# Optimization experiments

Hardware: AMD Instinct MI355X
Metric: run time of the kernel (lower is better)

Reference implementation:

```python
import jax
import jax.numpy as jnp
from jax import lax

D_MODEL = 2048
BATCH = 4
SEQ = 4096
DEPTH = 2

PLE_DIM = 256
HEAD_DIM = 64
BLOCK = 128
LN_EPS = 1e-5
D_FF = 5632
NEG_BIG = -1e30
F_MIN = 1e-6

A_Q_HEADS = 8
A_KV_HEADS = 2
A_GROUP = A_Q_HEADS // A_KV_HEADS
A_WINDOW = 128
A_WIDTH = A_Q_HEADS * HEAD_DIM
A_KV_WIDTH = A_KV_HEADS * HEAD_DIM

B_GROUPS = 4
B_GROUP_DIM = 128
B_CHUNK = 128
B_WIDTH = B_GROUPS * B_GROUP_DIM

C_HEADS = 4
C_KEY_DIM = 128
C_VAL_DIM = 128
C_WIDTH = C_HEADS * C_KEY_DIM
C_CHUNK = 64

D_PATTERNS = ((128, 1), (512, 4), (2048, 16))
D_N_GROUPS = 3
D_HEADS_PER_GROUP = 4
D_GROUP_WIDTH = D_HEADS_PER_GROUP * HEAD_DIM
D_WIDTH = D_N_GROUPS * D_GROUP_WIDTH

N_SOFTMAX_HEADS = A_Q_HEADS + D_N_GROUPS * D_HEADS_PER_GROUP
N_BRANCHES = 4
IN_SIZES = (A_WIDTH, A_KV_WIDTH, A_KV_WIDTH, B_WIDTH, B_WIDTH, C_WIDTH, C_WIDTH, C_WIDTH, C_WIDTH, D_WIDTH, D_WIDTH, D_WIDTH, N_BRANCHES * D_MODEL)
IN_WIDTH = A_WIDTH + 2 * A_KV_WIDTH + 2 * B_WIDTH + 4 * C_WIDTH + 3 * D_WIDTH + N_BRANCHES * D_MODEL

F32 = jnp.float32


def split_cols(z, sizes):
    out = []
    off = 0
    for sz in sizes:
        out.append(z[..., off:off + sz])
        off += sz
    return out


def layer_norm(x, g, b, eps=LN_EPS):
    xf = x.astype(F32)
    mu = jnp.mean(xf, axis=-1, keepdims=True)
    var = jnp.mean(jnp.square(xf - mu), axis=-1, keepdims=True)
    y = (xf - mu) * lax.rsqrt(var + eps) * g.astype(F32) + b.astype(F32)
    return y.astype(x.dtype)


def rms_norm(x, g, eps=LN_EPS):
    xf = x.astype(F32)
    y = xf * lax.rsqrt(jnp.mean(jnp.square(xf), axis=-1, keepdims=True) + eps) * g.astype(F32)
    return y.astype(x.dtype)


def swiglu(x, w_gate, w_up, w_down):
    return (jax.nn.silu(x @ w_gate) * (x @ w_up)) @ w_down


def alibi_slopes(n):
    return jnp.exp2(-8.0 * jnp.arange(1, n + 1, dtype=F32) / n)


def banded_attention(q, k, v, slopes, max_dist, dist_unit, sinks=None):
    n, length, hkv, grp, dh = q.shape
    nb = length // BLOCK
    qb = q.reshape(n, nb, BLOCK, hkv, grp, dh)

    def with_prev(t):
        tb = t.reshape(n, nb, BLOCK, hkv, dh)
        prev = jnp.pad(tb[:, :-1], ((0, 0), (1, 0), (0, 0), (0, 0), (0, 0)))
        return jnp.concatenate([prev, tb], axis=2)

    kk = with_prev(k)
    vv = with_prev(v)
    s = jnp.einsum('nbqhgd,nbkhd->nbhgqk', qb, kk).astype(F32) * (dh ** -0.5)
    q_off = jnp.arange(BLOCK)[:, None]
    k_off = jnp.arange(2 * BLOCK)[None, :]
    dist = q_off + BLOCK - k_off
    blk = jnp.arange(nb)[:, None, None]
    mask = (dist >= 0) & (dist <= max_dist) & (blk * BLOCK + k_off - BLOCK >= 0)
    dist_pos = jnp.maximum(dist, 0) * dist_unit
    bias = -slopes.astype(F32)[:, :, None, None] * dist_pos.astype(F32)
    s = jnp.where(mask[None, :, None, None], s + bias[None, None], NEG_BIG)
    m = jnp.max(s, axis=-1)
    if sinks is not None:
        sk = sinks.astype(F32)[None, None, :, :, None]
        m = jnp.maximum(m, sk)
    pr = jnp.exp(s - m[..., None])
    denom = jnp.sum(pr, axis=-1)
    if sinks is not None:
        denom = denom + jnp.exp(sk - m)
    o = jnp.einsum('nbhgqk,nbkhd->nbqhgd', pr, vv.astype(F32))
    o = o * jnp.transpose(1.0 / denom, (0, 1, 4, 2, 3))[..., None]
    lse = jnp.transpose(m + jnp.log(denom), (0, 1, 4, 2, 3))
    return o.reshape(n, length, hkv, grp, dh).astype(q.dtype), lse.reshape(n, length, hkv, grp)


def dilated_mixture(q, k, v, slopes):
    b, s = q.shape[:2]
    outs = []
    lses = []
    for g, (window, dil) in enumerate(D_PATTERNS):
        sub = s // dil
        sub_pad = -(-sub // BLOCK) * BLOCK

        def to_res(t):
            t = t.reshape(b, sub, dil, D_HEADS_PER_GROUP, HEAD_DIM).transpose(0, 2, 1, 3, 4)
            t = t.reshape(b * dil, sub, D_HEADS_PER_GROUP, HEAD_DIM)
            return jnp.pad(t, ((0, 0), (0, sub_pad - sub), (0, 0), (0, 0)))

        qr = to_res(q[:, :, g])
        kr = to_res(k[:, :, g])
        vr = to_res(v[:, :, g])
        o, lse = banded_attention(qr[:, :, :, None], kr, vr, slopes[g][:, None], window // dil, dil)
        o = o[:, :sub, :, 0].reshape(b, dil, sub, D_HEADS_PER_GROUP, HEAD_DIM)
        o = o.transpose(0, 2, 1, 3, 4).reshape(b, s, D_HEADS_PER_GROUP, HEAD_DIM)
        lse = lse[:, :sub, :, 0].reshape(b, dil, sub, D_HEADS_PER_GROUP)
        lse = lse.transpose(0, 2, 1, 3).reshape(b, s, D_HEADS_PER_GROUP)
        outs.append(o)
        lses.append(lse)
    w = jax.nn.softmax(jnp.stack(lses, axis=0), axis=0)
    out = jnp.sum(w[..., None] * jnp.stack(outs, axis=0).astype(F32), axis=0)
    return out.reshape(b, s, D_GROUP_WIDTH).astype(q.dtype)


def chunked_spatial_gating(u_pre, v_pre, ln_g, ln_b, w_s, b_s):
    b, s, _ = u_pre.shape
    u = jax.nn.gelu(u_pre, approximate=False)
    v = layer_norm(jax.nn.gelu(v_pre, approximate=False), ln_g, ln_b)
    v = v.reshape(b, s // B_CHUNK, B_CHUNK, B_GROUPS, B_GROUP_DIM)
    w_causal = jnp.tril(w_s)
    mixed = jnp.einsum('gts,bnsgc->bntgc', w_causal, v) + jnp.transpose(b_s)[None, None, :, :, None]
    return u * mixed.reshape(b, s, B_WIDTH)


def hgrn2_chunk_scan(q, k, v, log_f):
    b, s, h, dk = q.shape
    dv = v.shape[-1]
    n = s // C_CHUNK

    def chunks(t):
        return t.astype(F32).reshape(b, n, C_CHUNK, h, t.shape[-1]).transpose(1, 0, 3, 2, 4)

    qc, kc, vc, gc = chunks(q), chunks(k), chunks(v), chunks(log_f)
    causal = jnp.tril(jnp.ones((C_CHUNK, C_CHUNK), dtype=bool))[:, :, None]

    def step(state, inp):
        qi, ki, vi, gi = inp
        G = jnp.cumsum(gi, axis=2)
        rel = G[:, :, :, None, :] - G[:, :, None, :, :]
        decay = jnp.where(causal, jnp.exp(jnp.minimum(rel, 0.0)), 0.0)
        scores = jnp.einsum('bhtk,bhtsk,bhsk->bhts', qi, decay, ki)
        o = jnp.einsum('bhts,bhsv->bhtv', scores, vi) + jnp.einsum('bhtk,bhkv->bhtv', qi * jnp.exp(G), state)
        g_last = G[:, :, -1:, :]
        state = state * jnp.exp(G[:, :, -1])[..., None] + jnp.einsum('bhsk,bhsv->bhkv', ki * jnp.exp(g_last - G), vi)
        return state, o

    state0 = jnp.zeros((b, h, dk, dv), F32)
    _, o = lax.scan(step, state0, (qc, kc, vc, gc))
    return o.transpose(1, 0, 3, 2, 4).reshape(b, s, h, dv)


def hgrn2(q, f_pre, i_in, og_pre, lower_bound, norm_g):
    b, s, _ = q.shape
    lb = lower_bound.astype(F32)
    z = f_pre.astype(F32)
    f = lb + (1.0 - lb) * jax.nn.sigmoid(z)
    log_f = jnp.log(jnp.maximum(f, F_MIN))
    k = (1.0 - lb) * jax.nn.sigmoid(-z)
    o = hgrn2_chunk_scan(q.reshape(b, s, C_HEADS, C_KEY_DIM), k.reshape(b, s, C_HEADS, C_KEY_DIM),
                         i_in.reshape(b, s, C_HEADS, C_VAL_DIM), log_f.reshape(b, s, C_HEADS, C_KEY_DIM))
    o = rms_norm(o, norm_g.reshape(C_HEADS, C_VAL_DIM)).reshape(b, s, C_WIDTH)
    return (o * jax.nn.sigmoid(og_pre.astype(F32))).astype(q.dtype)


def hybrid_mixer(h, w_in, sinks, gmlp_ln_g, gmlp_ln_b, gmlp_w_s, gmlp_b_s, lower_bound, hgrn_norm_g,
                 w_br_a, w_br_b, w_br_c, w_br_d, w_out):
    b, s, _ = h.shape
    z = h @ w_in
    qa, ka, va, ub, vb, qc, fc, ic, gc, qd, kd, vd, gate_logits = split_cols(z, IN_SIZES)
    slopes = alibi_slopes(N_SOFTMAX_HEADS)
    o_a, _ = banded_attention(qa.reshape(b, s, A_KV_HEADS, A_GROUP, HEAD_DIM),
                              ka.reshape(b, s, A_KV_HEADS, HEAD_DIM),
                              va.reshape(b, s, A_KV_HEADS, HEAD_DIM),
                              slopes[:A_Q_HEADS].reshape(A_KV_HEADS, A_GROUP),
                              A_WINDOW - 1, 1, sinks.reshape(A_KV_HEADS, A_GROUP))
    o_a = o_a.reshape(b, s, A_WIDTH)
    o_b = chunked_spatial_gating(ub, vb, gmlp_ln_g, gmlp_ln_b, gmlp_w_s, gmlp_b_s)
    o_c = hgrn2(qc, fc, ic, gc, lower_bound, hgrn_norm_g)
    dshape = (b, s, D_N_GROUPS, D_HEADS_PER_GROUP, HEAD_DIM)
    o_d = dilated_mixture(qd.reshape(dshape), kd.reshape(dshape), vd.reshape(dshape),
                          slopes[A_Q_HEADS:].reshape(D_N_GROUPS, D_HEADS_PER_GROUP))
    gates = jax.nn.sigmoid(gate_logits.astype(F32)).reshape(b, s, N_BRANCHES, D_MODEL)
    merged = (gates[:, :, 0] * (o_a @ w_br_a) + gates[:, :, 1] * (o_b @ w_br_b)
              + gates[:, :, 2] * (o_c @ w_br_c) + gates[:, :, 3] * (o_d @ w_br_d))
    return merged.astype(h.dtype) @ w_out


def setup_inputs(seed: int = 0) -> dict:
    key = jax.random.key(seed)
    ks = jax.random.split(key, 24)
    beta = (8.0 * DEPTH) ** -0.25

    def nrm(k, shape, scale):
        return jax.random.normal(k, shape, F32) * scale

    return {
        'x': nrm(ks[0], (BATCH, SEQ, D_MODEL), 1.0),
        'p': nrm(ks[1], (DEPTH, BATCH, SEQ, PLE_DIM), 1.0),
        'ln_g': 1.0 + nrm(ks[2], (DEPTH, 3, D_MODEL), 0.02),
        'ln_b': nrm(ks[3], (DEPTH, 3, D_MODEL), 0.02),
        'ffn_w_gate': nrm(ks[4], (DEPTH, 2, D_MODEL, D_FF), D_MODEL ** -0.5),
        'ffn_w_up': nrm(ks[5], (DEPTH, 2, D_MODEL, D_FF), D_MODEL ** -0.5),
        'ffn_w_down': nrm(ks[6], (DEPTH, 2, D_FF, D_MODEL), beta * D_FF ** -0.5),
        'w_in': nrm(ks[7], (DEPTH, D_MODEL, IN_WIDTH), D_MODEL ** -0.5),
        'attn_sinks': nrm(ks[8], (DEPTH, A_Q_HEADS), 0.5),
        'gmlp_ln_g': 1.0 + nrm(ks[9], (DEPTH, B_WIDTH), 0.02),
        'gmlp_ln_b': nrm(ks[10], (DEPTH, B_WIDTH), 0.02),
        'gmlp_w_s': nrm(ks[11], (DEPTH, B_GROUPS, B_CHUNK, B_CHUNK), B_CHUNK ** -0.5),
        'gmlp_b_s': 1.0 + nrm(ks[12], (DEPTH, B_GROUPS, B_CHUNK), 0.02),
        'hgrn_lb_logits': nrm(ks[13], (DEPTH, C_WIDTH), 0.5),
        'hgrn_norm_g': 1.0 + nrm(ks[14], (DEPTH, C_WIDTH), 0.02),
        'w_br_a': nrm(ks[15], (DEPTH, A_WIDTH, D_MODEL), A_WIDTH ** -0.5),
        'w_br_b': nrm(ks[16], (DEPTH, B_WIDTH, D_MODEL), B_WIDTH ** -0.5),
        'w_br_c': nrm(ks[17], (DEPTH, C_WIDTH, D_MODEL), C_WIDTH ** -0.5),
        'w_br_d': nrm(ks[18], (DEPTH, D_GROUP_WIDTH, D_MODEL), D_GROUP_WIDTH ** -0.5),
        'w_out': nrm(ks[19], (DEPTH, D_MODEL, D_MODEL), beta * D_MODEL ** -0.5),
        'ple_w_proj': nrm(ks[20], (DEPTH, PLE_DIM, D_MODEL), beta * PLE_DIM ** -0.5),
        'ple_w_gate': nrm(ks[21], (DEPTH, D_MODEL, D_MODEL), D_MODEL ** -0.5),
# ... rest of the reference not shown
```

## Files before the change

### kernel.hip

```cpp
#include <hip/hip_runtime.h>
#include <hip/hip_cooperative_groups.h>
#include <cstdio>
#include <cstdint>
namespace cg = cooperative_groups;

#define LAS __attribute__((address_space(3)))
typedef unsigned short bf16_t;
typedef short bf16x8 __attribute__((ext_vector_type(8)));
typedef float f32x4 __attribute__((ext_vector_type(4)));
typedef float f32x2 __attribute__((ext_vector_type(2)));
typedef unsigned u32x4 __attribute__((ext_vector_type(4)));
typedef unsigned u32x2 __attribute__((ext_vector_type(2)));

constexpr int T_ = 16384, SEQ_ = 4096, D_ = 2048, FF_ = 5632, NIN_ = 14336, NZ_ = 6144, NGT_ = 8192, NO_ = 1792, PLE_ = 256;
constexpr int ZQA = 0, ZKA = 512, ZVA = 640, ZUB = 768, ZVB = 1280, ZQC = 1792, ZFC = 2304, ZIC = 2816, ZGC = 3328, ZQD = 3840, ZKD = 4608, ZVD = 5376;
constexpr float LN_EPS = 1e-5f;
constexpr float ALPHA = 1.41421356237f;
constexpr float LOG2E = 1.44269504089f;

constexpr size_t MiB = 1u << 20;
constexpr size_t WS_CTL = 0;
constexpr size_t WS_BAR = 768 * 1024, BAR_BYTES = 16384;
constexpr size_t WS_WGU = 1 * MiB;
constexpr size_t WS_WPG = WS_WGU + 88 * MiB;
constexpr size_t WS_WD = WS_WPG + 8 * MiB;
constexpr size_t WS_WIN = WS_WD + 44 * MiB;
constexpr size_t WS_WBR = WS_WIN + 56 * MiB;
constexpr size_t WS_WOUT = WS_WBR + 7 * MiB;
constexpr size_t WS_WPP = WS_WOUT + 8 * MiB;
constexpr size_t WS_PB = WS_WPP + 1 * MiB;
constexpr size_t WS_XB = WS_PB + 16 * MiB;
constexpr size_t WS_ZH = WS_XB + 64 * MiB;
constexpr size_t WS_GATE = WS_ZH + 192 * MiB;
constexpr size_t WS_O = WS_GATE + 256 * MiB;
constexpr size_t WS_HS = WS_O + 56 * MiB;
constexpr size_t WS_DPO = WS_HS + 32 * MiB;
constexpr size_t WS_DLSE = WS_DPO + 48 * MiB;
constexpr size_t WS_DS = WS_DLSE + 1 * MiB;
constexpr size_t WS_END = WS_DS + 64 * MiB;

constexpr int LDS_BYTES = 147456;

__device__ __forceinline__ float bf2f(unsigned b) { return __uint_as_float(b << 16); }
__device__ __forceinline__ float bflo(unsigned w) { return __uint_as_float(w << 16); }
__device__ __forceinline__ float bfhi(unsigned w) { return __uint_as_float(w & 0xffff0000u); }
__device__ __forceinline__ unsigned pk2(float lo, float hi) { unsigned r; asm("v_cvt_pk_bf16_f32 %0, %1, %2" : "=v"(r) : "v"(lo), "v"(hi)); return r; }
__device__ __forceinline__ float fexp(float x) { return __builtin_amdgcn_exp2f(x * LOG2E); }
__device__ __forceinline__ float frcp(float x) { return __builtin_amdgcn_rcpf(x); }
__device__ __forceinline__ float fsigmoid(float x) { return frcp(1.0f + fexp(-x)); }
__device__ __forceinline__ float gelu_erf(float x) { return 0.5f * x * (1.0f + erff(x * 0.70710678118f)); }
__device__ __forceinline__ float gelu_fast(float v) {
    const float av = fabsf(v), t = frcp(av * 0.2316418882f + 1.0f);
    float q = t * 0.5307027145f + (-0.7265760135f); q = q * t + 0.7107068705f; q = q * t + (-0.142248368f); q = q * t + 0.127414796f; q = q * t;
    const float e = __builtin_amdgcn_exp2f((v * v) * (-0.72134752044f));
    const float m = v * (q * e);
    return v < 0.f ? m : v - m;
}
__device__ __forceinline__ float wave_sum(float v) {
#pragma unroll
    for (int o = 1; o < 64; o <<= 1) v += __shfl_xor(v, o);
    return v;
}
__device__ __forceinline__ f32x4 mfma16(bf16x8 a, bf16x8 b, f32x4 c) { return __builtin_amdgcn_mfma_f32_16x16x32_bf16(a, b, c, 0, 0, 0); }
typedef short s16x4 __attribute__((ext_vector_type(4)));
__device__ __forceinline__ u32x2 tr16(const LAS bf16_t* p) { const s16x4 r = __builtin_amdgcn_ds_read_tr16_b64_v4i16((LAS s16x4*)p); return __builtin_bit_cast(u32x2, r); }
__device__ __forceinline__ bf16x8 mk8(u32x2 a, u32x2 b) { u32x4 t = {a.x, a.y, b.x, b.y}; return __builtin_bit_cast(bf16x8, t); }

namespace pg8 {
constexpr int BM = 256, BK = 64, HALF = 128, HTB = HALF * BK * 2, STAGE_BYTES = 8 * HTB, NXCD = 8, WGM = 8;
__device__ __forceinline__ int lds_byte(int r, int c) { const int st = (r >> 4) * 2 + (c >> 5), rr = r & 15, cc = c & 31, ob = rr * 64 + cc * 2; return st * 1024 + (ob ^ (((ob >> 9) & 1) << 5)); }
__device__ __forceinline__ void stage_rc(int b, int& R, int& C) { const int st = b / 1024, sb = b % 1024, swz = sb ^ (((sb >> 9) & 1) << 5); R = (st >> 1) * 16 + swz / 64; C = (st & 1) * 32 + (swz % 64) / 2; }
__device__ __forceinline__ int perm32(int rho) { const int n = rho >> 4, i = rho & 15; return 8 * (i >> 2) + 4 * n + (i & 3); }
struct Unit { int pm, pn; };
struct Gemm { const bf16_t* A; const bf16_t* Bt; int M, N, K; };
struct StaticOrder {
    int nM, nN, nwg, G, c;
    __device__ void init(int M, int N, int G_, int c_) { nM = M / BM; nN = N / BM; nwg = nM * nN; G = G_; c = c_; }
    __device__ bool next(int i, Unit& u) const {
        const long L = (long)i * G + c; if (L >= nwg) return false;
        int wgid = (int)L; { const int q = nwg / NXCD, r = nwg % NXCD, xcd = wgid % NXCD, off = wgid / NXCD; wgid = (xcd < r ? xcd * (q + 1) : r * (q + 1) + (xcd - r) * q) + off; }
        const int nig = WGM * nN, gid = wgid / nig, fm = gid * WGM, gsz = (nM - fm) < WGM ? (nM - fm) : WGM;
        u.pm = fm + ((wgid % nig) % gsz); u.pn = (wgid % nig) / gsz; return true;
    }
};

struct EpiSwiGLU {
    static constexpr bool PERM = true, HAS_MID = false;
    bf16_t* H; bf16_t* PP;
    __device__ __forceinline__ void mid(int, f32x4 (&)[2][2][4][2], const Unit&, int, int, int, int) const {}
    __device__ __forceinline__ void operator()(const f32x4 (&acc)[2][2][4][2], const Unit& u, int wr, int wc, int fr, int fq) const {
        const int row0 = u.pm * BM + wr * 64 + fr;
        if (u.pn < 44) {
            const int col0 = u.pn * 128 + wc * 32 + 8 * fq;
#pragma unroll
            for (int ai = 0; ai < 2; ++ai)
#pragma unroll
                for (int m = 0; m < 4; ++m) {
                    bf16_t* rowp = H + (size_t)(row0 + ai * HALF + m * 16) * FF_ + col0;
                    float h[8];
#pragma unroll
                    for (int n = 0; n < 2; ++n)
#pragma unroll
                        for (int j = 0; j < 4; ++j) { const float g = acc[ai][0][m][n][j], up = acc[ai][1][m][n][j]; h[n * 4 + j] = g * fsigmoid(g) * up; }
                    u32x4 w; w.x = pk2(h[0], h[1]); w.y = pk2(h[2], h[3]); w.z = pk2(h[4], h[5]); w.w = pk2(h[6], h[7]);
                    *(u32x4*)rowp = w;
// ... 263 lines not shown
#undef PG8_SA
#undef PG8_SB
#undef PG8_STAGE
#undef PG8_LDA
#undef PG8_LDB
#undef PG8_MMA
#undef PG8_WAIT_V
#undef PG8_WAIT_L
#undef PG8_BAR
#undef PG8_SCHED
}
}

typedef __attribute__((address_space(1))) unsigned gu32;
#define XB_TMO      128
#define XB_XCNT(j)  (256  + 64 * (j))
#define XB_XSUB(j)  (1280 + 64 * (j))
#define XB_XGEN(j)  (2304 + 64 * (j))
#define XB_TOP      3328
#define XB_TOPGEN   3392
#define XCD_BAR_WORDS 3456
#define XB_SPIN_CAP (1u << 18)

__device__ __forceinline__ unsigned xb_ld(unsigned* p)              { return __hip_atomic_load(p, __ATOMIC_RELAXED, __HIP_MEMORY_SCOPE_AGENT); }
__device__ __forceinline__ unsigned xb_add(unsigned* p, unsigned v) { return __hip_atomic_fetch_add(p, v, __ATOMIC_RELAXED, __HIP_MEMORY_SCOPE_AGENT); }
__device__ __forceinline__ unsigned xb_xcc_id() { return (unsigned)__builtin_amdgcn_s_getreg((3 << 11) | 20) & 0xFu; }
#define XB_SPIN(cond, bar) do { unsigned _sp = 0; while (cond) { __builtin_amdgcn_s_sleep(1); \
    if ((++_sp & 255u) == 0u) { if (xb_ld(&(bar)[XB_TMO])) break; if (_sp > XB_SPIN_CAP) { atomicAdd(&(bar)[XB_TMO], 1u); break; } } } } while (0)

struct XcdBarrier {
    unsigned* bar; unsigned x;
    volatile LAS unsigned* st;
};

__device__ __forceinline__ XcdBarrier xcd_barrier_post(unsigned* bar, volatile LAS unsigned* st) {
    XcdBarrier b; b.bar = bar; b.x = xb_xcc_id(); b.st = st;
    if (threadIdx.x == 0) (void)xb_add(&bar[XB_XCNT(b.x)], 1u);
    return b;
}
__device__ __forceinline__ void xcd_barrier_complete(unsigned* bar, unsigned x, unsigned& nloc, unsigned& nx) {
    const unsigned G = gridDim.x * gridDim.y * gridDim.z;
    unsigned sum, cnt, mine, sp = 0u;
    for (;;) {
        sum = 0u; cnt = 0u; mine = 0u;
#pragma unroll
        for (unsigned j = 0; j < 16; ++j) { const unsigned c = xb_ld(&bar[XB_XCNT(j)]); sum += c; cnt += (c > 0u) ? 1u : 0u; mine = (j == x) ? c : mine; }
        if (sum == G) break;
        __builtin_amdgcn_s_sleep(1);
        if ((++sp & 255u) == 0u) { if (xb_ld(&bar[XB_TMO])) break; if (sp > XB_SPIN_CAP) { atomicAdd(&bar[XB_TMO], 1u); break; } }
    }
    nloc = mine > 0u ? mine : 1u; nx = cnt > 0u ? cnt : 1u;
}

__device__ __forceinline__ void xcd_barrier(const XcdBarrier& b) {
    asm volatile("s_waitcnt vmcnt(0)" ::: "memory");
    __syncthreads();
    if (threadIdx.x == 0) {
        unsigned* bar = b.bar;
        __builtin_amdgcn_s_waitcnt(0);
        unsigned nloc = b.st[0], nx = b.st[1];
        if (nloc == 0u) { xcd_barrier_complete(bar, b.x, nloc, nx); b.st[0] = nloc; b.st[1] = nx; }
        const unsigned old = xb_add(&bar[XB_XSUB(b.x)], 1u);
        const unsigned gen = old / nloc;
        if (old + 1u == (gen + 1u) * nloc) {
            __builtin_amdgcn_fence(__ATOMIC_RELEASE, "agent");
            asm volatile("s_waitcnt vmcnt(0)" ::: "memory");
            const unsigned og = xb_add(&bar[XB_TOP], 1u);
            const unsigned tg = og / nx;
            if (og + 1u == (tg + 1u) * nx) xb_add(&bar[XB_TOPGEN], 1u);
            else XB_SPIN(xb_ld(&bar[XB_TOPGEN]) == tg, bar);
            __builtin_amdgcn_fence(__ATOMIC_ACQUIRE, "agent");
            xb_add(&bar[XB_XGEN(b.x)], 1u);
            asm volatile("s_waitcnt vmcnt(0)" ::: "memory");
        } else {
            XB_SPIN(xb_ld(&bar[XB_XGEN(b.x)]) == gen, bar);
            __builtin_amdgcn_fence(__ATOMIC_ACQUIRE, "agent");
            asm volatile("s_waitcnt vmcnt(0)" ::: "memory");
        }
    }
    __syncthreads();
}


struct Args { const float* in[22]; float* out; unsigned char* ws; int ph_lo, ph_hi; };

typedef LAS unsigned long long* PTab;
__device__ __forceinline__ const float* ldptr(PTab pt, int k) {
    const unsigned long long v = pt[k];
    const unsigned lo = __builtin_amdgcn_readfirstlane((unsigned)v), hi = __builtin_amdgcn_readfirstlane((unsigned)(v >> 32));
    return (const float*)(__attribute__((address_space(1))) const float*)(((unsigned long long)hi << 32) | lo);
}

__device__ __forceinline__ int conv_row(int n, int mode, int rowoff) {
    if (mode == 0) return rowoff + n;
    if (mode == 3) { const int br = n >> 11, mc = n & 2047, q = mc >> 6, mcl = mc & 63; return rowoff + 256 * q + 128 * (br >> 1) + 32 * (mcl >> 4) + 8 * ((mcl >> 2) & 3) + 4 * (br & 1) + (mcl & 3); }
    return (n >> 7) * 256 + (n & 127) + (mode == 2 ? 128 : 0);
}
__device__ __forceinline__ void conv_mat(const float* W, int ldw, int K, int N, bf16_t* WT, int pitch, int koff, int mode, int rowoff, int gw, int ngw, int lane) {
    const int nblk = N / 64, nitems = (K / 64) * nblk;
    const int c = lane & 15, q = lane >> 4;
    f32x4 v[16];
    if (gw < nitems) { const int kb = gw / nblk, nb = gw - kb * nblk; const float* src = W + (size_t)(64 * kb + 16 * q) * ldw + 64 * nb + 4 * c;
#pragma unroll
        for (int j = 0; j < 16; ++j) v[j] = __builtin_nontemporal_load((const f32x4*)(src + (size_t)j * ldw)); }
    for (int item = gw; item < nitems; item += ngw) {
        const int kb = item / nblk, nb = item - kb * nblk, k0 = 64 * kb, n0 = 64 * nb;
        u32x4 o[8];
#pragma unroll
        for (int i = 0; i < 4; ++i) {
            o[2 * i].x = pk2(v[0][i], v[1][i]); o[2 * i].y = pk2(v[2][i], v[3][i]); o[2 * i].z = pk2(v[4][i], v[5][i]); o[2 * i].w = pk2(v[6][i], v[7][i]);
            o[2 * i + 1].x = pk2(v[8][i], v[9][i]); o[2 * i + 1].y = pk2(v[10][i], v[11][i]); o[2 * i + 1].z = pk2(v[12][i], v[13][i]); o[2 * i + 1].w = pk2(v[14][i], v[15][i]);
        }
        const int nx = item + ngw;
        if (nx < nitems) { const int kb2 = nx / nblk, nb2 = nx - kb2 * nblk; const float* src = W + (size_t)(64 * kb2 + 16 * q) * ldw + 64 * nb2 + 4 * c;
#pragma unroll
            for (int j = 0; j < 16; ++j) v[j] = __builtin_nontemporal_load((const f32x4*)(src + (size_t)j * ldw)); }
        const int rb = conv_row(n0 + 4 * c, mode, rowoff);
#pragma unroll
        for (int i = 0; i < 4; ++i) {
            bf16_t* dst = WT + (size_t)(rb + i) * pitch + koff + k0 + 16 * q;
            *(u32x4*)dst = o[2 * i]; *(u32x4*)(dst + 8) = o[2 * i + 1];
        }
    }
}

__device__ __forceinline__ void convert_phase(PTab pt, int l, LAS unsigned char* lds, int tid, int wave, int lane, int bid, int G) {
    unsigned char* ws = (unsigned char*)ldptr(pt, 23);
    const int gw = bid * 8 + wave, ngw = G * 8;
    for (int s = 0; s < 2; ++s) {
        bf16_t* wgu = (bf16_t*)(ws + WS_WGU + (size_t)s * 44 * MiB);
        conv_mat(ldptr(pt, 4) + (size_t)(l * 2 + s) * D_ * FF_, FF_, D_, FF_, wgu, D_, 0, 1, 0, gw, ngw, lane);
        conv_mat(ldptr(pt, 5) + (size_t)(l * 2 + s) * D_ * FF_, FF_, D_, FF_, wgu, D_, 0, 2, 0, gw, ngw, lane);
        conv_mat(ldptr(pt, 6) + (size_t)(l * 2 + s) * D_ * FF_, D_, FF_, D_, (bf16_t*)(ws + WS_WD + (size_t)s * 22 * MiB), FF_, 0, 0, 0, gw, ngw, lane);
    }
    conv_mat(ldptr(pt, 7) + (size_t)l * D_ * NIN_, NIN_, D_, NZ_, (bf16_t*)(ws + WS_WIN), D_, 0, 0, 0, gw, ngw, lane);
    conv_mat(ldptr(pt, 7) + (size_t)l * D_ * NIN_ + NZ_, NIN_, D_, NGT_, (bf16_t*)(ws + WS_WIN), D_, 0, 3, NZ_, gw, ngw, lane);
    conv_mat(ldptr(pt, 15) + (size_t)l * 512 * D_, D_, 512, D_, (bf16_t*)(ws + WS_WBR), NO_, 0, 0, 0, gw, ngw, lane);
    conv_mat(ldptr(pt, 16) + (size_t)l * 512 * D_, D_, 512, D_, (bf16_t*)(ws + WS_WBR), NO_, 512, 0, 0, gw, ngw, lane);
    conv_mat(ldptr(pt, 17) + (size_t)l * 512 * D_, D_, 512, D_, (bf16_t*)(ws + WS_WBR), NO_, 1024, 0, 0, gw, ngw, lane);
    conv_mat(ldptr(pt, 18) + (size_t)l * 256 * D_, D_, 256, D_, (bf16_t*)(ws + WS_WBR), NO_, 1536, 0, 0, gw, ngw, lane);
    conv_mat(ldptr(pt, 19) + (size_t)l * D_ * D_, D_, D_, D_, (bf16_t*)(ws + WS_WOUT), D_, 0, 0, 0, gw, ngw, lane);
    conv_mat(ldptr(pt, 20) + (size_t)l * PLE_ * D_, D_, PLE_, D_, (bf16_t*)(ws + WS_WPP), PLE_, 0, 0, 0, gw, ngw, lane);
    conv_mat(ldptr(pt, 21) + (size_t)l * D_ * D_, D_, D_, D_, (bf16_t*)(ws + WS_WPG), D_, 0, 0, 0, gw, ngw, lane);
    if (l == 0) {
        const size_t gt = (size_t)bid * 512 + tid, nth = (size_t)G * 512;
        const f32x4* x4 = (const f32x4*)ldptr(pt, 0); u32x2* xb = (u32x2*)(ws + WS_XB);
        for (size_t i = gt; i < (size_t)T_ * D_ / 4; i += nth) { const f32x4 v = x4[i]; u32x2 w; w.x = pk2(v[0], v[1]); w.y = pk2(v[2], v[3]); xb[i] = w; }
        const f32x4* p4 = (const f32x4*)ldptr(pt, 1); u32x2* pb = (u32x2*)(ws + WS_PB);
        for (size_t i = gt; i < (size_t)2 * T_ * PLE_ / 4; i += nth) { const f32x4 v = p4[i]; u32x2 w; w.x = pk2(v[0], v[1]); w.y = pk2(v[2], v[3]); pb[i] = w; }
    }
}

__device__ __forceinline__ void ln_phase(float* X, bf16_t* XB, const float* g, const float* b, bool final_, int wave, int lane, int bid, int G) {
    const int gw = bid * 8 + wave, ngw = G * 8;
    for (int row0 = gw; row0 < T_; row0 += 4 * ngw) {
        f32x4 v[4][8];
#pragma unroll
        for (int r = 0; r < 4; ++r) { const int row = min(row0 + r * ngw, T_ - 1); const f32x4* xr = (const f32x4*)(X + (size_t)row * D_) + lane;
#pragma unroll
            for (int j = 0; j < 8; ++j) v[r][j] = xr[64 * j]; }
        float mean[4], rstd[4];
#pragma unroll
        for (int r = 0; r < 4; ++r) { float s = 0.f;
#pragma unroll
            for (int j = 0; j < 8; ++j) s += (v[r][j][0] + v[r][j][1]) + (v[r][j][2] + v[r][j][3]);
            mean[r] = s; }
#pragma unroll
        for (int o = 1; o < 64; o <<= 1) {
#pragma unroll
            for (int r = 0; r < 4; ++r) mean[r] += __shfl_xor(mean[r], o); }
#pragma unroll
        for (int r = 0; r < 4; ++r) { mean[r] *= (1.f / D_); float s2 = 0.f;
#pragma unroll
            for (int j = 0; j < 8; ++j) { v[r][j] = v[r][j] - mean[r]; s2 += (v[r][j][0] * v[r][j][0] + v[r][j][1] * v[r][j][1]) + (v[r][j][2] * v[r][j][2] + v[r][j][3] * v[r][j][3]); }
            rstd[r] = s2; }
#pragma unroll
        for (int o = 1; o < 64; o <<= 1) {
#pragma unroll
            for (int r = 0; r < 4; ++r) rstd[r] += __shfl_xor(rstd[r], o); }
#pragma unroll
        for (int r = 0; r < 4; ++r) rstd[r] = 1.f / sqrtf(rstd[r] * (1.f / D_) + LN_EPS);
#pragma unroll
        for (int j = 0; j < 8; ++j) {
            const f32x4 gg = ((const f32x4*)g)[lane + 64 * j], bb = ((const f32x4*)b)[lane + 64 * j];
#pragma unroll
            for (int r = 0; r < 4; ++r) { const int row = row0 + r * ngw;
                if (row < T_) { const f32x4 y = v[r][j] * rstd[r] * gg + bb;
                    if (final_) ((f32x4*)(X + (size_t)row * D_))[lane + 64 * j] = y;
                    else { u32x2 w; w.x = pk2(y[0], y[1]); w.y = pk2(y[2], y[3]); ((u32x2*)(XB + (size_t)row * D_))[lane + 64 * j] = w; } } }
        }
    }
}

__device__ __forceinline__ void attn_unit(LAS unsigned char* L, const bf16_t* Z, int unit, const float* sinks, bf16_t* O, float* DPO, float* DLSE, int tid, int wave, int lane) {
    int qcol, kcol, vcol, base, blk, dil, max_dist, grp = 0, hh = 0; float slope_u, sink = 0.f; bool isA;
    if (unit < 1024) {
        isA = true; blk = unit & 31; const int head = (unit >> 5) & 7, b = unit >> 8, kvh = head >> 2;
        qcol = ZQA + head * 64; kcol = ZKA + kvh * 64; vcol = ZVA + kvh * 64; base = b * SEQ_; dil = 1; max_dist = 127;
        slope_u = __builtin_amdgcn_exp2f(-8.0f * (float)(head + 1) / 20.0f); sink = sinks[head]; hh = head;
    } else {
        isA = false; const int u2 = unit - 1024; grp = u2 >> 9; const int u3 = u2 & 511;
        dil = (grp == 0) ? 1 : (grp == 1 ? 4 : 16); const int nbk = 32 / dil;
        blk = u3 % nbk; const int r = (u3 / nbk) % dil; hh = (u3 / 32) & 3; const int b = u3 >> 7;
        qcol = ZQD + grp * 256 + hh * 64; kcol = ZKD + grp * 256 + hh * 64; vcol = ZVD + grp * 256 + hh * 64; base = b * SEQ_ + r; max_dist = 128;
        slope_u = __builtin_amdgcn_exp2f(-8.0f * (float)(8 + 4 * grp + hh + 1) / 20.0f) * (float)dil;
    }
    LAS bf16_t* Qs = (LAS bf16_t*)L;
    LAS bf16_t* Ks = Qs + 128 * 72;
    LAS bf16_t* Vs = Ks + 272 * 72;
    for (int i = tid; i < 1024; i += 512) { const int r = i >> 3, c = i & 7; const size_t tok = (size_t)(base + (blk * 128 + r) * dil);
        *(LAS u32x4*)(Qs + r * 72 + c * 8) = *(const u32x4*)(Z + tok * NZ_ + qcol + c * 8); }
    {
        u32x4 kv[5], vv[5];
#pragma unroll
        for (int it = 0; it < 5; ++it) { const int i = tid + it * 512; const int r = i >> 3, c = i & 7; const int sub = blk * 128 - 128 + r; const bool ok = (i < 2176) && (r < 256) && (sub >= 0);
            kv[it] = (u32x4){0u, 0u, 0u, 0u}; vv[it] = (u32x4){0u, 0u, 0u, 0u};
            if (ok) { const size_t tok = (size_t)(base + sub * dil); kv[it] = *(const u32x4*)(Z + tok * NZ_ + kcol + c * 8); vv[it] = *(const u32x4*)(Z + tok * NZ_ + vcol + c * 8); } }
#pragma unroll
        for (int it = 0; it < 5; ++it) { const int i = tid + it * 512; const int r = i >> 3, c = i & 7;
            if (i < 2176) {
                *(LAS u32x4*)(Ks + r * 72 + c * 8) = kv[it];
                *(LAS u32x4*)(Vs + r * 72 + c * 8) = vv[it]; } }
    }
    __syncthreads();
    const int q0 = wave * 16, qi = lane & 15, g = lane >> 4;
    bf16x8 bq[2];
#pragma unroll
    for (int ks = 0; ks < 2; ++ks) bq[ks] = *(const LAS bf16x8*)(Qs + (q0 + qi) * 72 + ks * 32 + g * 8);
    f32x4 st[10];
#pragma unroll
    for (int i = 0; i < 10; ++i) { f32x4 acc = {0.f, 0.f, 0.f, 0.f};
#pragma unroll
        for (int ks = 0; ks < 2; ++ks) { const bf16x8 ak = *(const LAS bf16x8*)(Ks + ((wave + i) * 16 + qi) * 72 + ks * 32 + g * 8); acc = mfma16(ak, bq[ks], acc); }
        st[i] = acc; }
    float mx = -3.0e38f;
    const int q = q0 + qi;
#pragma unroll
    for (int i = 0; i < 10; ++i)
// ... 206 lines not shown
        for (int i = 0; i < 8; ++i) vw[i] = vraw[2 * i] | (vraw[2 * i + 1] << 16);
        *(LAS u32x4*)(vt + k * 72 + 16 * qtr) = (u32x4){vw[0], vw[1], vw[2], vw[3]}; *(LAS u32x4*)(vt + k * 72 + 16 * qtr + 8) = (u32x4){vw[4], vw[5], vw[6], vw[7]};
    }
    __syncthreads();
    const int qi = lane & 15, g = lane >> 4, tt = wave & 3, vh = wave >> 2;
    const bf16_t* hs = HS + (size_t)unit * 16384;
    bf16x8 ahs[4][4];
#pragma unroll
    for (int ks = 0; ks < 4; ++ks)
#pragma unroll
        for (int v_ = 0; v_ < 4; ++v_) ahs[ks][v_] = *(const bf16x8*)(hs + (16 * (4 * vh + v_) + qi) * 128 + ks * 32 + g * 8);
    unsigned graw[8][2];
#pragma unroll
    for (int r = 0; r < 8; ++r) { const size_t tok = (size_t)(tok0 + 8 * wave + r); graw[r][0] = Z[tok * NZ_ + ZGC + h * 128 + lane]; graw[r][1] = Z[tok * NZ_ + ZGC + h * 128 + 64 + lane]; }
    f32x4 sc[4];
#pragma unroll
    for (int st = 0; st < 4; ++st) { sc[st] = (f32x4){0.f, 0.f, 0.f, 0.f};
        if (st <= tt) {
#pragma unroll
            for (int ks = 0; ks < 4; ++ks) { const int ro = (ks * 32 + 8 * g + (qi >> 2)) * 72 + 4 * (qi & 3);
                const bf16x8 a = mk8(tr16(kT + ro + 16 * st), tr16(kT + ro + 4 * 72 + 16 * st)), b = mk8(tr16(qT + ro + 16 * tt), tr16(qT + ro + 4 * 72 + 16 * tt));
                sc[st] = mfma16(a, b, sc[st]); }
#pragma unroll
            for (int j = 0; j < 4; ++j) if (16 * st + 4 * g + j > 16 * tt + qi) sc[st][j] = 0.f;
        } }
    f32x4 o[4];
#pragma unroll
    for (int v_ = 0; v_ < 4; ++v_) o[v_] = (f32x4){0.f, 0.f, 0.f, 0.f};
#pragma unroll
    for (int i = 0; i < 2; ++i) {
        u32x4 pw; pw.x = pk2(sc[2 * i][0], sc[2 * i][1]); pw.y = pk2(sc[2 * i][2], sc[2 * i][3]); pw.z = pk2(sc[2 * i + 1][0], sc[2 * i + 1][1]); pw.w = pk2(sc[2 * i + 1][2], sc[2 * i + 1][3]);
        const bf16x8 bp = __builtin_bit_cast(bf16x8, pw);
#pragma unroll
        for (int v_ = 0; v_ < 4; ++v_) { const LAS bf16_t* vr = vt + (16 * (4 * vh + v_) + qi) * 72 + 4 * g;
            const u32x2 va = *(const LAS u32x2*)(vr + (2 * i) * 16), vb = *(const LAS u32x2*)(vr + (2 * i + 1) * 16);
            o[v_] = mfma16(mk8(va, vb), bp, o[v_]); } }
#pragma unroll
    for (int ks = 0; ks < 4; ++ks) { const int ro = (ks * 32 + 8 * g + (qi >> 2)) * 72 + 4 * (qi & 3) + 16 * tt; const bf16x8 b = mk8(tr16(qC + ro), tr16(qC + ro + 4 * 72));
#pragma unroll
        for (int v_ = 0; v_ < 4; ++v_) o[v_] = mfma16(ahs[ks][v_], b, o[v_]); }
#pragma unroll
    for (int v_ = 0; v_ < 4; ++v_) *(LAS f32x4*)(oL + (16 * tt + qi) * 132 + 16 * (4 * vh + v_) + 4 * g) = o[v_];
    __syncthreads();
    const float ng0 = ng[h * 128 + lane], ng1 = ng[h * 128 + 64 + lane];
#pragma unroll
    for (int r = 0; r < 8; ++r) { const int t = 8 * wave + r;
        const float x0 = oL[t * 132 + lane], x1 = oL[t * 132 + 64 + lane];
        const float ss = wave_sum(x0 * x0 + x1 * x1);
        const float rs = 1.0f / sqrtf(ss * (1.f / 128.f) + LN_EPS);
        const size_t tok = (size_t)(tok0 + t);
        const float g0 = bf2f(graw[r][0]), g1 = bf2f(graw[r][1]);
        const float y0 = x0 * rs * ng0 * fsigmoid(g0), y1 = x1 * rs * ng1 * fsigmoid(g1);
        O[tok * NO_ + 1024 + h * 128 + lane] = (bf16_t)(pk2(y0, 0.f) & 0xffffu);
        O[tok * NO_ + 1024 + h * 128 + 64 + lane] = (bf16_t)(pk2(y1, 0.f) & 0xffffu); }
    __syncthreads();
}

__device__ __forceinline__ void dcomb_phase(const float* DPO, const float* DLSE, bf16_t* O, int tid, int bid, int G) {
    const int nth = G * 512;
#pragma unroll 4
    for (int i = bid * 512 + tid; i < T_ * 64; i += nth) { const int t = i >> 6, c4 = (i & 63) * 4, h = c4 >> 6;
        const float l0 = DLSE[((size_t)0 * T_ + t) * 4 + h], l1 = DLSE[((size_t)1 * T_ + t) * 4 + h], l2 = DLSE[((size_t)2 * T_ + t) * 4 + h];
        const float m = fmaxf(l0, fmaxf(l1, l2));
        float w0 = fexp(l0 - m), w1 = fexp(l1 - m), w2 = fexp(l2 - m); const float inv = 1.0f / (w0 + w1 + w2); w0 *= inv; w1 *= inv; w2 *= inv;
        const f32x4 a = *(const f32x4*)(DPO + ((size_t)0 * T_ + t) * 256 + c4), b = *(const f32x4*)(DPO + ((size_t)1 * T_ + t) * 256 + c4), c = *(const f32x4*)(DPO + ((size_t)2 * T_ + t) * 256 + c4);
        const f32x4 r = w0 * a + w1 * b + w2 * c;
        u32x2 w; w.x = pk2(r[0], r[1]); w.y = pk2(r[2], r[3]);
        *(u32x2*)(O + (size_t)t * NO_ + 1536 + c4) = w; }
}

constexpr int NPH_LAYER = 14, NPH = 2 * NPH_LAYER;
__global__ void __launch_bounds__(512, 2) hybrid_fwd(Args a) {
    extern __shared__ __attribute__((aligned(16))) unsigned char lds_raw[];
    LAS unsigned char* lds = (LAS unsigned char*)lds_raw;
    PTab pt = (PTab)(lds + 131072);
    if (threadIdx.x == 0) {
#pragma unroll
        for (int i = 0; i < 22; ++i) pt[i] = (unsigned long long)a.in[i];
        pt[22] = (unsigned long long)a.out; pt[23] = (unsigned long long)a.ws;
    }
    if (threadIdx.x < 8) ((LAS unsigned*)(lds + 131072 + 512))[threadIdx.x] = 0u;
    __syncthreads();
    const int ph_lo = a.ph_lo, ph_hi = a.ph_hi;
    XcdBarrier bar = xcd_barrier_post((unsigned*)(a.ws + WS_CTL + WS_BAR), (volatile LAS unsigned*)(lds + 131072 + 512));
    for (int ph = ph_lo; ph < ph_hi; ++ph) {
        const int l = ph / NPH_LAYER, p = ph - l * NPH_LAYER;
        pg8::StaticOrder S;
        int tid = threadIdx.x; asm volatile("" : "+v"(tid));
        int bid = blockIdx.x, G = gridDim.x; asm volatile("" : "+s"(bid), "+s"(G));
        const int lane = tid & 63, wave = __builtin_amdgcn_readfirstlane(tid >> 6);
        unsigned char* ws = (unsigned char*)ldptr(pt, 23);
#define P_X ((float*)ldptr(pt, 22))
#define P_XB ((bf16_t*)(ws + WS_XB))
#define P_ZH ((bf16_t*)(ws + WS_ZH))
#define P_GATE ((bf16_t*)(ws + WS_GATE))
#define P_O ((bf16_t*)(ws + WS_O))
#define P_DS ((float*)(ws + WS_DS))
#define P_DEC ((float*)(ws + WS_CTL))
#define P_HS ((bf16_t*)(ws + WS_HS))
#define P_DPO ((float*)(ws + WS_DPO))
#define P_DLSE ((float*)(ws + WS_DLSE))
        switch (p) {
        case 0: if (l == 0) convert_phase(pt, 0, lds, tid, wave, lane, bid, G); break;
        case 1: case 11: {
            const int s = (p == 1) ? 0 : 1; const int n_ = (p == 1) ? 2 * FF_ : 2 * FF_ + D_;
            pg8::Gemm g{P_XB, (const bf16_t*)(ws + WS_WGU + (size_t)s * 44 * MiB), T_, n_, D_}; S.init(T_, n_, G, bid);
            pg8::EpiSwiGLU E{P_ZH, P_GATE}; pg8::gemm_phase(lds, g, S, E);
        } break;
        case 2: {
            pg8::Gemm g{P_ZH, (const bf16_t*)(ws + WS_WD), T_, D_, FF_}; S.init(T_, D_, G, bid);
            pg8::EpiResidT<false> E{P_X, P_XB, nullptr, ALPHA, 0.5f}; pg8::gemm_phase<pg8::EpiResidT<false>, true>(lds, g, S, E);
        } break;
        case 3: case 10: case 13: {
            const int which = (p == 3) ? 0 : (p == 10 ? 1 : 2);
            ln_phase(P_X, P_XB, ldptr(pt, 2) + (size_t)(l * 3 + which) * D_, ldptr(pt, 3) + (size_t)(l * 3 + which) * D_, (l == 1 && p == 13), wave, lane, bid, G);
            if (p == 13 && l == 0) convert_phase(pt, 1, lds, tid, wave, lane, bid, G);
            if (p == 10) { int kp = PLE_; asm volatile("" : "+s"(kp)); pg8::Gemm g2{(const bf16_t*)(ws + WS_PB) + (size_t)l * T_ * PLE_, (const bf16_t*)(ws + WS_WPP), T_, D_, kp}; S.init(T_, D_, G, bid);
                pg8::EpiBf16 E2{P_GATE, D_}; pg8::gemm_phase(lds, g2, S, E2); }
        } break;
        case 4: {
            pg8::Gemm g{P_XB, (const bf16_t*)(ws + WS_WIN), T_, NIN_, D_}; S.init(T_, NIN_, G, bid);
            pg8::EpiZ E{P_ZH, P_GATE}; pg8::gemm_phase(lds, g, S, E);
        } break;
        case 5: {
            for (int u = bid; u < 2560; u += G) attn_unit(lds, P_ZH, u, ldptr(pt, 8) + l * 8, P_O, P_DPO, P_DLSE, tid, wave, lane);
            for (int u = bid; u < 512; u += G) gmlp_unit(lds, P_ZH, u, ldptr(pt, 9) + l * 512, ldptr(pt, 10) + l * 512, ldptr(pt, 11) + (size_t)l * 65536, ldptr(pt, 12) + l * 512, P_O, tid, wave, lane);
            for (int u = bid; u < 1024; u += G) hgrn_c1_unit(lds, P_ZH, u, ldptr(pt, 13), l, P_DS, P_DEC, tid, wave, lane);
        } break;
        case 6: hgrn_scan_phase(P_DS, P_DEC, P_HS, tid, bid, G); break;
        case 7: {
            for (int u = bid; u < 1024; u += G) hgrn_c3_unit(lds, P_ZH, u, ldptr(pt, 13), l, P_HS, ldptr(pt, 14) + l * 512, P_O, tid, wave, lane);
            dcomb_phase(P_DPO, P_DLSE, P_O, tid, bid, G);
        } break;
        case 8: {
            pg8::Gemm g{P_O, (const bf16_t*)(ws + WS_WBR), T_, D_, NO_}; S.init(T_, D_, G, bid);
            pg8::EpiBR E{P_ZH, P_GATE}; pg8::gemm_phase(lds, g, S, E);
        } break;
        case 9: {
            pg8::Gemm g{P_ZH, (const bf16_t*)(ws + WS_WOUT), T_, D_, D_}; S.init(T_, D_, G, bid);
            pg8::EpiResidT<false> E{P_X, P_XB, nullptr, ALPHA, 1.0f}; pg8::gemm_phase(lds, g, S, E);
        } break;
        case 12: {
            pg8::Gemm g{P_ZH, (const bf16_t*)(ws + WS_WD + (size_t)22 * MiB), T_, D_, FF_}; S.init(T_, D_, G, bid);
            pg8::EpiResidT<true> E{P_X, P_XB, P_GATE, ALPHA, 0.5f}; pg8::gemm_phase<pg8::EpiResidT<true>, true>(lds, g, S, E);
        } break;
        default: break;
        }
        if (ph + 1 < ph_hi) { if (ph_hi > 1000) { __threadfence(); cg::this_grid().sync(); } else xcd_barrier(bar); }
    }
}

extern "C" void kernel_launch(void* const* d_in, const int* in_sizes, int n_in, void* d_out, int out_size, void* d_ws, size_t ws_size, hipStream_t stream) {
    static int grid = 0;
    if (grid == 0) {
        if (n_in != 22 || out_size != T_ * D_ || ws_size < WS_END) { fprintf(stderr, "kernel_launch: unexpected shapes (n_in %d out %d ws %zu need %zu)\n", n_in, out_size, ws_size, (size_t)WS_END); grid = -1; return; }
        int dev = 0, cus = 0, per_cu = 0;
        hipGetDevice(&dev); hipDeviceGetAttribute(&cus, hipDeviceAttributeMultiprocessorCount, dev);
        if (hipFuncSetAttribute((const void*)hybrid_fwd, hipFuncAttributeMaxDynamicSharedMemorySize, LDS_BYTES) != hipSuccess) { fprintf(stderr, "kernel_launch: hipFuncSetAttribute failed\n"); grid = -1; return; }
        hipOccupancyMaxActiveBlocksPerMultiprocessor(&per_cu, (const void*)hybrid_fwd, 512, LDS_BYTES);
        (void)hipGetLastError();
        if (per_cu < 1) per_cu = 1;
        grid = cus * 1;
    }
    if (grid < 0) return;
    if (hipMemsetAsync((char*)d_ws + WS_CTL + WS_BAR, 0, BAR_BYTES, stream) != hipSuccess) { fprintf(stderr, "kernel_launch: memset failed\n"); return; }
    Args a{};
    for (int i = 0; i < 22; ++i) a.in[i] = (const float*)d_in[i];
    a.out = (float*)d_out; a.ws = (unsigned char*)d_ws; a.ph_lo = 0; a.ph_hi = NPH;
    void* args[] = {&a};
    hipError_t e = hipLaunchCooperativeKernel((const void*)hybrid_fwd, dim3(grid), dim3(512), args, LDS_BYTES, stream);
    if (e != hipSuccess) fprintf(stderr, "cooperative launch failed: %s (grid %d)\n", hipGetErrorString(e), grid);
}
```

Measured before the change: 7.496 ms.

## Replace grid barriers with local panel barriers around row-local LN phases

Result: no change. 7.451 ms (-0.6%).

```diff
diff --git a/kernel.hip b/kernel.hip
--- a/kernel.hip
+++ b/kernel.hip
@@ -20,7 +20,7 @@
 
 constexpr size_t MiB = 1u << 20;
 constexpr size_t WS_CTL = 0;
-constexpr size_t WS_BAR = 768 * 1024, BAR_BYTES = 16384;
+constexpr size_t WS_BAR = 768 * 1024, BAR_BYTES = 32768;
 constexpr size_t WS_WGU = 1 * MiB;
 constexpr size_t WS_WPG = WS_WGU + 88 * MiB;
 constexpr size_t WS_WD = WS_WPG + 8 * MiB;
@@ -450,6 +450,20 @@
 }
 
 
+__device__ __forceinline__ void panel_barrier(unsigned* cnt, unsigned& epoch) {
+    asm volatile("s_waitcnt vmcnt(0)" ::: "memory");
+    __syncthreads();
+    ++epoch;
+    if (threadIdx.x == 0) {
+        (void)xb_add(cnt, 1u);
+        unsigned sp = 0u;
+        while (xb_ld(cnt) < 4u * epoch) { __builtin_amdgcn_s_sleep(1); if (++sp > (1u << 22)) break; }
+        __builtin_amdgcn_fence(__ATOMIC_ACQUIRE, "agent");
+        asm volatile("s_waitcnt vmcnt(0)" ::: "memory");
+    }
+    __syncthreads();
+}
+
 struct Args { const float* in[22]; float* out; unsigned char* ws; int ph_lo, ph_hi; };
 
 typedef LAS unsigned long long* PTab;
@@ -519,9 +533,9 @@
     }
 }
 
-__device__ __forceinline__ void ln_phase(float* X, bf16_t* XB, const float* g, const float* b, bool final_, int wave, int lane, int bid, int G) {
-    const int gw = bid * 8 + wave, ngw = G * 8;
-    for (int row0 = gw; row0 < T_; row0 += 4 * ngw) {
+__device__ __forceinline__ void ln_phase(float* X, bf16_t* XB, const float* g, const float* b, bool final_, int first, int rstep, int bstep, int nb, int lane) {
+    const int ngw = rstep;
+    for (int bi = 0, row0 = first; bi < nb; ++bi, row0 += bstep) {
         f32x4 v[4][8];
 #pragma unroll
         for (int r = 0; r < 4; ++r) { const int row = min(row0 + r * ngw, T_ - 1); const f32x4* xr = (const f32x4*)(X + (size_t)row * D_) + lane;
@@ -894,6 +908,8 @@
     if (threadIdx.x < 8) ((LAS unsigned*)(lds + 131072 + 512))[threadIdx.x] = 0u;
     __syncthreads();
     const int ph_lo = a.ph_lo, ph_hi = a.ph_hi;
+    unsigned pepoch = 0u; bool fast = false;
+    if (threadIdx.x == 0 && blockIdx.x < 8) __hip_atomic_store((unsigned*)(a.ws + WS_CTL + WS_BAR + 15400) + blockIdx.x, xb_xcc_id(), __ATOMIC_RELAXED, __HIP_MEMORY_SCOPE_AGENT);
     XcdBarrier bar = xcd_barrier_post((unsigned*)(a.ws + WS_CTL + WS_BAR), (volatile LAS unsigned*)(lds + 131072 + 512));
     for (int ph = ph_lo; ph < ph_hi; ++ph) {
         const int l = ph / NPH_LAYER, p = ph - l * NPH_LAYER;
@@ -925,7 +941,8 @@
         } break;
         case 3: case 10: case 13: {
             const int which = (p == 3) ? 0 : (p == 10 ? 1 : 2);
-            ln_phase(P_X, P_XB, ldptr(pt, 2) + (size_t)(l * 3 + which) * D_, ldptr(pt, 3) + (size_t)(l * 3 + which) * D_, (l == 1 && p == 13), wave, lane, bid, G);
+            if (fast) ln_phase(P_X, P_XB, ldptr(pt, 2) + (size_t)(l * 3 + which) * D_, ldptr(pt, 3) + (size_t)(l * 3 + which) * D_, (l == 1 && p == 13), (8 * (bid & 7) + ((bid >> 3) & 7)) * 256 + (bid >> 6) * 64 + wave * 8, 1, 4, 2, lane);
+            else ln_phase(P_X, P_XB, ldptr(pt, 2) + (size_t)(l * 3 + which) * D_, ldptr(pt, 3) + (size_t)(l * 3 + which) * D_, (l == 1 && p == 13), bid * 8 + wave, G * 8, 32 * G, (T_ + 32 * G - 1) / (32 * G), lane);
             if (p == 13 && l == 0) convert_phase(pt, 1, lds, tid, wave, lane, bid, G);
             if (p == 10) { int kp = PLE_; asm volatile("" : "+s"(kp)); pg8::Gemm g2{(const bf16_t*)(ws + WS_PB) + (size_t)l * T_ * PLE_, (const bf16_t*)(ws + WS_WPP), T_, D_, kp}; S.init(T_, D_, G, bid);
                 pg8::EpiBf16 E2{P_GATE, D_}; pg8::gemm_phase(lds, g2, S, E2); }
@@ -958,7 +975,14 @@
         } break;
         default: break;
         }
-        if (ph + 1 < ph_hi) { if (ph_hi > 1000) { __threadfence(); cg::this_grid().sync(); } else xcd_barrier(bar); }
+        if (ph + 1 < ph_hi) {
+            if (ph_hi > 1000) { __threadfence(); cg::this_grid().sync(); }
+            else if (fast && (p == 2 || p == 8 || p == 9 || p == 11))
+                panel_barrier((unsigned*)(ws + WS_CTL + WS_BAR + 16384) + 64 * (8 * (bid & 7) + ((bid >> 3) & 7)), pepoch);
+            else xcd_barrier(bar);
+            if (ph == 0) { if (threadIdx.x == 0 && xb_xcc_id() != xb_ld((unsigned*)(ws + WS_CTL + WS_BAR + 15400) + (blockIdx.x & 7))) (void)xb_add((unsigned*)(ws + WS_CTL + WS_BAR + 15360), 1u); }
+            if (ph == 1) fast = (G == 256) && (__builtin_amdgcn_readfirstlane(xb_ld((unsigned*)(ws + WS_CTL + WS_BAR + 15360))) == 0u);
+        }
     }
 }
 
```
